# Performance work log

Measured on AMD Instinct MI355X. Metric: run time of the kernel, lower is better.

## Reference

```python
import math
import jax, jax.numpy as jnp
from jax import lax

D_MODEL = 2048
BATCH = 8
SEQ = 2048
DEPTH = 1

GRID_W = 64
CTX_LEN = 256
HEAD_DIM = 128
N_HEADS = 8
N_KV_HEADS = 2
GROUP = N_HEADS // N_KV_HEADS
WINDOW = 128
BLOCK = 128
NBAND = -(-WINDOW // BLOCK)
BAND = (2 * NBAND + 1) * BLOCK
ROT_HALF = HEAD_DIM // 2
ROPE_BASE = 10000.0
SSM_WIDTH = D_MODEL // 4
SSM_GROUP = 16
SSM_GROUPS = SSM_WIDTH // SSM_GROUP
SSM_STATE = 64
D_FF = 4 * D_MODEL
Q_W = N_HEADS * HEAD_DIM
KV_W = N_KV_HEADS * HEAD_DIM
IN_COLS = Q_W + 2 * KV_W + SSM_WIDTH + 2 * D_MODEL
SPLIT_AT = (Q_W, Q_W + KV_W, Q_W + 2 * KV_W, Q_W + 2 * KV_W + SSM_WIDTH,
            Q_W + 2 * KV_W + SSM_WIDTH + D_MODEL)
ALPHA = (2.0 * DEPTH) ** 0.25
BETA = (8.0 * DEPTH) ** -0.25
LN_EPS = 1e-6
NEG_INF = -1e30


def layer_norm(x):
    xf = x.astype(jnp.float32)
    mu = jnp.mean(xf, -1, keepdims=True)
    var = jnp.mean(jnp.square(xf - mu), -1, keepdims=True)
    return ((xf - mu) * lax.rsqrt(var + LN_EPS)).astype(x.dtype)


def post_norm(x, g, b):
    return layer_norm(x) * g + b


def axial_rope_tables(n_tokens):
    rows = n_tokens // GRID_W
    row = jnp.repeat(jnp.arange(rows), GRID_W)
    col = jnp.tile(jnp.arange(GRID_W), rows)
    n_freq = ROT_HALF // 2
    freqs = ROPE_BASE ** (-jnp.arange(n_freq, dtype=jnp.float32) / n_freq)
    ang_r = row.astype(jnp.float32)[:, None] * freqs
    ang_c = col.astype(jnp.float32)[:, None] * freqs
    ang = jnp.concatenate([ang_r, ang_r, ang_c, ang_c], -1)
    return jnp.cos(ang), jnp.sin(ang)


def rotate_axial(x):
    h = ROT_HALF // 2
    a, b = x[..., :ROT_HALF], x[..., ROT_HALF:]
    return jnp.concatenate([-a[..., h:], a[..., :h], -b[..., h:], b[..., :h]], -1)


def apply_rope(x, cos, sin):
    cos = cos[:, None, :].astype(x.dtype)
    sin = sin[:, None, :].astype(x.dtype)
    return x * cos + rotate_axial(x) * sin


def windowed_gqa_latent(q, k, v, k_ctx, v_ctx, sink):
    bsz, n_tok = q.shape[0], q.shape[1]
    n_ctx = k_ctx.shape[1]
    nb = n_tok // BLOCK
    scale = HEAD_DIM ** -0.5
    qb = q.reshape(bsz, nb, BLOCK, N_KV_HEADS, GROUP, HEAD_DIM)

    def band(t):
        tp = jnp.pad(t, ((0, 0), (NBAND * BLOCK, NBAND * BLOCK), (0, 0), (0, 0)))
        tp = tp.reshape(bsz, nb + 2 * NBAND, BLOCK, N_KV_HEADS, HEAD_DIM)
        return jnp.concatenate([tp[:, j:j + nb] for j in range(2 * NBAND + 1)], axis=2)

    kb, vb = band(k), band(v)
    q_pos = jnp.arange(n_tok).reshape(nb, BLOCK)
    k_pos = (jnp.arange(nb)[:, None] - NBAND) * BLOCK + jnp.arange(BAND)[None, :]
    valid = ((jnp.abs(q_pos[:, :, None] - k_pos[:, None, :]) <= WINDOW)
             & (k_pos >= 0)[:, None, :] & (k_pos < n_tok)[:, None, :])
    s_loc = jnp.einsum('bnqkgd,bnjkd->bnkgqj', qb, kb, preferred_element_type=jnp.float32) * scale
    s_loc = jnp.where(valid[None, :, None, None], s_loc, NEG_INF)
    s_ctx = jnp.einsum('bnqkgd,bckd->bnkgqc', qb, k_ctx, preferred_element_type=jnp.float32) * scale
    s_sink = jnp.broadcast_to(sink.astype(jnp.float32).reshape(1, 1, N_KV_HEADS, GROUP, 1, 1),
                              s_loc.shape[:-1] + (1,))
    p = jax.nn.softmax(jnp.concatenate([s_loc, s_ctx, s_sink], -1), axis=-1).astype(v.dtype)
    out = (jnp.einsum('bnkgqj,bnjkd->bnqkgd', p[..., :BAND], vb)
           + jnp.einsum('bnkgqc,bckd->bnqkgd', p[..., BAND:BAND + n_ctx], v_ctx))
    return out.reshape(bsz, n_tok, Q_W)


def context_attention(q, k, v, sink):
    bsz, n_ctx = q.shape[0], q.shape[1]
    scale = HEAD_DIM ** -0.5
    qg = q.reshape(bsz, n_ctx, N_KV_HEADS, GROUP, HEAD_DIM)
    s = jnp.einsum('bqkgd,bckd->bkgqc', qg, k, preferred_element_type=jnp.float32) * scale
    s_sink = jnp.broadcast_to(sink.astype(jnp.float32).reshape(1, N_KV_HEADS, GROUP, 1, 1),
                              s.shape[:-1] + (1,))
    p = jax.nn.softmax(jnp.concatenate([s, s_sink], -1), axis=-1).astype(v.dtype)
    out = jnp.einsum('bkgqc,bckd->bqkgd', p[..., :n_ctx], v)
    return out.reshape(bsz, n_ctx, Q_W)


def s5_discretise(a_re, a_im, log_dt, b_re, b_im):
    lam = lax.complex(a_re.astype(jnp.float32), a_im.astype(jnp.float32))
    dt = jnp.exp(log_dt.astype(jnp.float32))[:, None]
    lam_bar = jnp.exp(lam * dt)
    b = lax.complex(b_re.astype(jnp.float32), b_im.astype(jnp.float32))
    b_bar = ((lam_bar - 1.0) / lam)[..., None] * b
    return lam_bar, b_bar


def _linear_recurrence(e1, e2):
    a1, b1 = e1
    a2, b2 = e2
    return a1 * a2, a2 * b1 + b2


def s5_scan(u, lam_bar, b_bar, reverse, s0=None):
    bu = jnp.einsum('blgh,gph->blgp', u, b_bar)
    if s0 is not None:
        edge = u.shape[1] - 1 if reverse else 0
        bu = bu.at[:, edge].add(lam_bar * s0)
    a = jnp.broadcast_to(lam_bar, bu.shape)
    _, s = lax.associative_scan(_linear_recurrence, (a, bu), reverse=reverse, axis=1)
    return s


def s5_readout(s, c_re, c_im):
    cmat = lax.complex(c_re.astype(jnp.float32), c_im.astype(jnp.float32))
    return jnp.real(jnp.einsum('blgp,ghp->blgh', s, cmat))


def s5_bidirectional(u_lat, u_ctx, a_re, a_im, log_dt, b_re, b_im, c_re, c_im, d_skip, need_ctx):
    ul = u_lat.astype(jnp.float32).reshape(u_lat.shape[0], u_lat.shape[1], SSM_GROUPS, SSM_GROUP)
    uc = u_ctx.astype(jnp.float32).reshape(u_ctx.shape[0], u_ctx.shape[1], SSM_GROUPS, SSM_GROUP)
    dsk = d_skip.astype(jnp.float32)
    y_lat = dsk * ul
    y_ctx = dsk * uc
    for direction, reverse in enumerate((False, True)):
        lam_bar, b_bar = s5_discretise(a_re[direction], a_im[direction], log_dt[direction],
                                       b_re[direction], b_im[direction])
        s_ctx = s5_scan(uc, lam_bar, b_bar, reverse)
        s_init = s_ctx[:, 0] if reverse else s_ctx[:, -1]
        s_lat = s5_scan(ul, lam_bar, b_bar, reverse, s_init)
        y_lat = y_lat + s5_readout(s_lat, c_re[direction], c_im[direction])
        if need_ctx:
            y_ctx = y_ctx + s5_readout(s_ctx, c_re[direction], c_im[direction])
    y_lat = y_lat.reshape(u_lat.shape).astype(u_lat.dtype)
    y_ctx = y_ctx.reshape(u_ctx.shape).astype(u_ctx.dtype) if need_ctx else None
    return y_lat, y_ctx


def gelu_glu(y, w_glu):
    z = jax.nn.gelu(y) @ w_glu
    return z[..., :SSM_WIDTH] * jax.nn.sigmoid(z[..., SSM_WIDTH:])


def hybrid_mixer(h_lat, h_ctx, w_in, attn_sink, a_re, a_im, log_dt, b_re, b_im, c_re, c_im, d_skip,
                 w_glu, w_attn_up, w_ssm_up, w_out, need_ctx):
    q_l, k_l, v_l, u_l, ga_l, gs_l = jnp.split(h_lat @ w_in, SPLIT_AT, axis=-1)
    q_c, k_c, v_c, u_c, ga_c, gs_c = jnp.split(h_ctx @ w_in, SPLIT_AT, axis=-1)

    def heads(t, n):
        return t.reshape(t.shape[0], t.shape[1], n, HEAD_DIM)

    cos, sin = axial_rope_tables(h_lat.shape[1])
    q_l = apply_rope(heads(q_l, N_HEADS), cos, sin)
    k_l = apply_rope(heads(k_l, N_KV_HEADS), cos, sin)
    k_c, v_c = heads(k_c, N_KV_HEADS), heads(v_c, N_KV_HEADS)
    attn_l = windowed_gqa_latent(q_l, k_l, heads(v_l, N_KV_HEADS), k_c, v_c, attn_sink)
    ssm_l, ssm_c = s5_bidirectional(u_l, u_c, a_re, a_im, log_dt, b_re, b_im, c_re, c_im, d_skip, need_ctx)

    def merge(attn, ssm, ga, gs):
        attn_d = attn @ w_attn_up
        ssm_d = gelu_glu(ssm, w_glu) @ w_ssm_up
        return (jax.nn.sigmoid(ga) * attn_d + jax.nn.sigmoid(gs) * ssm_d) @ w_out

    y_lat = merge(attn_l, ssm_l, ga_l, gs_l)
    y_ctx = None
    if need_ctx:
        attn_c = context_attention(heads(q_c, N_HEADS), k_c, v_c, attn_sink)
        y_ctx = merge(attn_c, ssm_c, ga_c, gs_c)
    return y_lat, y_ctx


def squared_relu_mlp(h, w1, b1, w2, b2):
    return jnp.square(jax.nn.relu(h @ w1 + b1)) @ w2 + b2


def setup_inputs(seed: int = 0) -> dict:
    key = jax.random.key(seed)
    ks = jax.random.split(key, 28)
    f32 = jnp.float32

    def nrm(k, shape, s):
        return jax.random.normal(k, shape, f32) * s

    G, P, HG = SSM_GROUPS, SSM_STATE, SSM_GROUP
    return {
        'x': nrm(ks[0], (BATCH, SEQ, D_MODEL), 1.0),
        'c': nrm(ks[1], (BATCH, D_MODEL), 1.0),
        'ctx': nrm(ks[2], (BATCH, CTX_LEN, D_MODEL), 1.0),
        'c_ctx': nrm(ks[3], (D_MODEL,), 1.0),
        'w_ada': nrm(ks[4], (DEPTH, D_MODEL, 6 * D_MODEL), D_MODEL ** -0.5),
        'b_ada': nrm(ks[5], (DEPTH, 6 * D_MODEL), 0.01),
        'w_in': nrm(ks[6], (DEPTH, D_MODEL, IN_COLS), D_MODEL ** -0.5),
        'attn_sink': nrm(ks[7], (DEPTH, N_HEADS), 0.5),
        'ssm_a_re': -0.5 + nrm(ks[8], (DEPTH, 2, G, P), 0.01),
        'ssm_a_im': jnp.pi * jnp.arange(P, dtype=f32) + nrm(ks[9], (DEPTH, 2, G, P), 0.01),
        'ssm_log_dt': jax.random.uniform(ks[10], (DEPTH, 2, G), f32, math.log(1e-3), math.log(1e-1)),
        'ssm_b_re': nrm(ks[11], (DEPTH, 2, G, P, HG), (2 * HG) ** -0.5),
        'ssm_b_im': nrm(ks[12], (DEPTH, 2, G, P, HG), (2 * HG) ** -0.5),
        'ssm_c_re': nrm(ks[13], (DEPTH, 2, G, HG, P), P ** -0.5),
        'ssm_c_im': nrm(ks[14], (DEPTH, 2, G, HG, P), P ** -0.5),
        'ssm_d': nrm(ks[15], (DEPTH, G, HG), 0.5),
        'w_glu': nrm(ks[16], (DEPTH, SSM_WIDTH, 2 * SSM_WIDTH), SSM_WIDTH ** -0.5),
        'w_attn_up': nrm(ks[17], (DEPTH, Q_W, D_MODEL), Q_W ** -0.5),
        'w_ssm_up': nrm(ks[18], (DEPTH, SSM_WIDTH, D_MODEL), SSM_WIDTH ** -0.5),
        'w_out': nrm(ks[19], (DEPTH, D_MODEL, D_MODEL), BETA * D_MODEL ** -0.5),
        'ln_mix_g': 1.0 + nrm(ks[20], (DEPTH, D_MODEL), 0.01),
        'ln_mix_b': nrm(ks[21], (DEPTH, D_MODEL), 0.01),
        'w_mlp1': nrm(ks[22], (DEPTH, D_MODEL, D_FF), D_MODEL ** -0.5),
        'b_mlp1': nrm(ks[23], (DEPTH, D_FF), 0.01),
        'w_mlp2': nrm(ks[24], (DEPTH, D_FF, D_MODEL), BETA * D_FF ** -0.5),
        'b_mlp2': nrm(ks[25], (DEPTH, D_MODEL), 0.01),
        'ln_mlp_g': 1.0 + nrm(ks[26], (DEPTH, D_MODEL), 0.01),
        'ln_mlp_b': nrm(ks[27], (DEPTH, D_MODEL), 0.01),
    }


def reference(x, c, ctx, c_ctx, w_ada, b_ada, w_in, attn_sink, ssm_a_re, ssm_a_im, ssm_log_dt,
              ssm_b_re, ssm_b_im, ssm_c_re, ssm_c_im, ssm_d, w_glu, w_attn_up, w_ssm_up, w_out,
              ln_mix_g, ln_mix_b, w_mlp1, b_mlp1, w_mlp2, b_mlp2, ln_mlp_g, ln_mlp_b):
    ctx_s = ctx
    for layer in range(DEPTH):
        last = layer == DEPTH - 1
# ... rest of the reference not shown
```

## Files before the change

### kernel.hip

```cpp
#include <hip/hip_runtime.h>
#include <hip/hip_cooperative_groups.h>
#include <cstdio>
#include <cstdint>
namespace cg = cooperative_groups;

#ifndef N_LAUNCH_MODE
#define N_LAUNCH_MODE 1
#endif

#ifndef PROBE_MASK
#define PROBE_MASK 0
#endif
#define LAS __attribute__((address_space(3)))
typedef unsigned short bf16_t;
typedef short bf16x8 __attribute__((ext_vector_type(8)));
typedef float f32x4 __attribute__((ext_vector_type(4)));
typedef float f32x2 __attribute__((ext_vector_type(2)));
typedef unsigned u32x4 __attribute__((ext_vector_type(4)));
typedef unsigned u32x2 __attribute__((ext_vector_type(2)));

constexpr int DM = 2048, NB = 8, SEQ = 2048, CTXL = 256, HD = 128, NH = 8;
constexpr int QW = 1024, SW = 512, INC = 6144, DFF = 8192;
constexpr int MLAT = NB * SEQ, MCTX = NB * CTXL, MALL = MLAT + MCTX;
constexpr int KROWS = SEQ + CTXL;
// ... 399 lines not shown
        if (wr == 0) PG8_BAR;
        { const int l2 = lane_id(); E(acc, cur, wr, wc, l2 & 15, l2 >> 4, lds, wid, l2); }
        if (!has_next) break;
#pragma unroll
        for (int a = 0; a < 2; ++a)
#pragma unroll
            for (int b = 0; b < 2; ++b)
#pragma unroll
                for (int m = 0; m < 4; ++m)
#pragma unroll
                    for (int n = 0; n < 2; ++n) acc[a][b][m][n] = (f32x4){0.f, 0.f, 0.f, 0.f};
        cur = nxt; cA = nA; cB = nB; ++ui;
        if (wr == 1) PG8_BAR;
    }
    PG8_WAIT_V(0);
    PG8_BAR;
#undef PG8_SA
#undef PG8_SB
#undef PG8_STAGE
#undef PG8_LDA
#undef PG8_LDB
#undef PG8_MMA
#undef PG8_WAIT_V
#undef PG8_WAIT_L
#undef PG8_BAR
#undef PG8_SCHED
}

__device__ __forceinline__ int src_col(int mode, int n) {
    if (mode == 1) { if (n >= 1280) return n; const int pos = n & 127, mm = pos >> 1, sec = pos & 1; const int i = mm + ((mm >= 32) ? 32 : 0); return (n & ~127) + i + 32 * sec; }
    if (mode == 2) { const int t = n >> 8, w = n & 255; return (w < 128) ? t * 128 + w : 512 + t * 128 + (w - 128); }
    return n;
}
__device__ __forceinline__ void p0_transpose_item(const float* W, int K, int N, bf16_t* WT, int mode, LAS float* scr, int item, int lane) {
    const int nblk = N / 32, kb = item / nblk, nb = item % nblk, k0 = 64 * kb, n0 = 32 * nb;
    const int sc = src_col(mode, n0 + (lane & 31));
#pragma unroll 8
    for (int i = 0; i < 32; ++i) { const int kk = 2 * i + (lane >> 5); scr[kk * 33 + (lane & 31)] = W[(size_t)(k0 + kk) * N + sc]; }
    LDS_WAIT(); asm volatile("" ::: "memory");
    const int c = lane & 7;
#pragma unroll
    for (int j = 0; j < 4; ++j) { const int n = (lane >> 3) + 8 * j; const LAS float* s = scr + (8 * c) * 33 + n;
        u32x4 o; o.x = pk2(s[0 * 33], s[1 * 33]); o.y = pk2(s[2 * 33], s[3 * 33]); o.z = pk2(s[4 * 33], s[5 * 33]); o.w = pk2(s[6 * 33], s[7 * 33]);
        *(u32x4*)(WT + (size_t)(n0 + n) * K + k0 + 8 * c) = o; }
    LDS_WAIT(); asm volatile("" ::: "memory");
}

__device__ __forceinline__ void ada_item(LAS unsigned char* lds, int item, int tid) {
    LAS float* scv = (LAS float*)lds;
    LAS float* red = (LAS float*)(lds + 73728);
    for (int i = tid; i < 9 * DM; i += 512) { const float v = (i < 8 * DM) ? KP->in[1][i] : KP->in[3][i - 8 * DM]; scv[i] = v / (1.f + __expf(-v)); }
    __syncthreads();
    const int cl = tid & 15, kg = tid >> 4, n0 = item * 64;
    const float* w = KP->in[4] + (size_t)(kg * 64) * 12288 + n0 + 4 * cl;
    f32x4 a[9];
#pragma unroll
    for (int m = 0; m < 9; ++m) a[m] = (f32x4){0.f, 0.f, 0.f, 0.f};
#pragma unroll 4
    for (int k = 0; k < 64; ++k) { const f32x4 wv = *(const f32x4*)(w + (size_t)k * 12288);
#pragma unroll
        for (int m = 0; m < 9; ++m) a[m] += wv * scv[m * DM + kg * 64 + k]; }
#pragma unroll
    for (int m = 0; m < 9; ++m) *(LAS f32x4*)(red + (kg * 9 + m) * 64 + 4 * cl) = a[m];
    __syncthreads();
    float* MOD = (float*)(KP->ws + WS_MOD);
    for (int i = tid; i < 9 * 64; i += 512) { const int m = i >> 6, col = i & 63; float s = KP->in[5][n0 + col];
        for (int q = 0; q < 32; ++q) s += red[(q * 9 + m) * 64 + col];
        MOD[(size_t)m * 12288 + n0 + col] = s; }
    __syncthreads();
}

__device__ __forceinline__ void s5_precompute(LAS unsigned char* lds, int g, int tid) {
    LAS float* Ere = (LAS float*)lds;
    LAS float* Eim = Ere + 2176;
    LAS float* Bre = Eim + 2176;
    LAS float* Bim = Bre + 2048;
    LAS float* Cre = Bim + 2048;
    LAS float* Cim = Cre + 2048;
    LAS float* Cf = Cim + 2048;
    float* LAMT = (float*)(KP->ws + WS_LAMT);
    if (tid < 128) {
        const int dir = tid >> 6, pp = tid & 63;
        const float are = KP->in[8][(dir * 32 + g) * 64 + pp], aim = KP->in[9][(dir * 32 + g) * 64 + pp];
        const float dt = expf(KP->in[10][dir * 32 + g]);
        const float mag = expf(are * dt); float sn, cs; sincosf(aim * dt, &sn, &cs);
        const float lr = mag * cs, li = mag * sn;
        const float nr = lr - 1.f, ni = li, den = are * are + aim * aim;
        Cf[tid * 2] = (nr * are + ni * aim) / den; Cf[tid * 2 + 1] = (ni * are - nr * aim) / den;
        float er = 1.f, ei = 0.f;
        for (int d = 0; d <= 16; ++d) { Ere[tid * 17 + d] = er; Eim[tid * 17 + d] = ei;
            if (d == 16) { LAMT[((g * 2 + dir) * 2 + 0) * 64 + pp] = er; LAMT[((g * 2 + dir) * 2 + 1) * 64 + pp] = ei; }
            const float t = er * lr - ei * li; ei = er * li + ei * lr; er = t; }
    }
    __syncthreads();
    for (int idx = tid; idx < 2048; idx += 512) { const int dir = idx >> 10, pp = (idx >> 4) & 63, h = idx & 15;
        const size_t si = ((size_t)(dir * 32 + g) * 64 + pp) * 16 + h; const float br = KP->in[11][si], bi = KP->in[12][si];
        const float cr = Cf[(dir * 64 + pp) * 2], ci = Cf[(dir * 64 + pp) * 2 + 1];
        Bre[idx] = cr * br - ci * bi; Bim[idx] = cr * bi + ci * br;
        const int hh = (idx >> 6) & 15, p2 = idx & 63; const size_t ci2 = ((size_t)(dir * 32 + g) * 16 + hh) * 64 + p2;
        Cre[idx] = KP->in[13][ci2]; Cim[idx] = KP->in[14][ci2]; }
    __syncthreads();
    bf16_t* Wm = (bf16_t*)(KP->ws + WS_WMAT) + (size_t)g * 256 * 256;
    bf16_t* Mm = (bf16_t*)(KP->ws + WS_MMAT) + (size_t)g * 256 * 512;
    for (int idx = tid; idx < 65536; idx += 512) {
        {
            const int n = idx >> 8, k = idx & 255, dir = n >> 7, ri = (n >> 6) & 1, pp = n & 63, j = k >> 4, hh = k & 15, e = dir ? j : 15 - j;
            const float er = Ere[(dir * 64 + pp) * 17 + e], ei = Eim[(dir * 64 + pp) * 17 + e], br = Bre[(dir * 64 + pp) * 16 + hh], bi = Bim[(dir * 64 + pp) * 16 + hh];
            Wm[idx] = (bf16_t)f2bf(ri ? (er * bi + ei * br) : (er * br - ei * bi));
        }
        {
            const int row = idx >> 8, t = row >> 4, hh = row & 15, cc = idx & 255, dir = cc >> 7, ri = (cc >> 6) & 1, pp = cc & 63, e = dir ? 16 - t : t + 1;
            const float er = Ere[(dir * 64 + pp) * 17 + e], ei = Eim[(dir * 64 + pp) * 17 + e], cr = Cre[(dir * 16 + hh) * 64 + pp], ci = Cim[(dir * 16 + hh) * 64 + pp];
            Mm[(size_t)row * 512 + 256 + cc] = (bf16_t)f2bf(ri ? -(cr * ei + ci * er) : (cr * er - ci * ei));
        }
    }
    if (tid < 496) {
        const int dd = tid / 16 - 15, hh = tid & 15, e = dd < 0 ? -dd : dd;
        float kv[16];
#pragma unroll
        for (int q = 0; q < 16; ++q) kv[q] = 0.f;
#pragma unroll
        for (int dir = 0; dir < 2; ++dir) {
            const bool on = dir == 0 ? (dd >= 0) : (dd <= 0);
            if (on) {
                for (int pp = 0; pp < 64; ++pp) {
                    const float er = Ere[(dir * 64 + pp) * 17 + e], ei = Eim[(dir * 64 + pp) * 17 + e], cr = Cre[(dir * 16 + hh) * 64 + pp], ci = Cim[(dir * 16 + hh) * 64 + pp];
                    const float gr = cr * er - ci * ei, gi = cr * ei + ci * er;
#pragma unroll
                    for (int q = 0; q < 16; ++q) kv[q] += gr * Bre[(dir * 64 + pp) * 16 + q] - gi * Bim[(dir * 64 + pp) * 16 + q];
                }
            }
        }
        if (dd == 0) { const float dv = KP->in[15][g * 16 + hh];
#pragma unroll
            for (int q = 0; q < 16; ++q) kv[q] += (q == hh) ? dv : 0.f; }
        u32x4 w0, w1;
        w0.x = pk2(kv[0], kv[1]); w0.y = pk2(kv[2], kv[3]); w0.z = pk2(kv[4], kv[5]); w0.w = pk2(kv[6], kv[7]);
        w1.x = pk2(kv[8], kv[9]); w1.y = pk2(kv[10], kv[11]); w1.z = pk2(kv[12], kv[13]); w1.w = pk2(kv[14], kv[15]);
        for (int t = 0; t < 16; ++t) { const int j = t - dd; if (j >= 0 && j < 16) { bf16_t* dst = Mm + (size_t)(t * 16 + hh) * 512 + j * 16; *(u32x4*)dst = w0; *(u32x4*)(dst + 8) = w1; } }
    }
    __syncthreads();
}

__device__ __forceinline__ void step_prologue(LAS unsigned char* lds, int tid) {
    const int lane = tid & 63, wave = tid >> 6;
    for (int it = blockIdx.x; it < 225; it += gridDim.x) {
        if (it < 32) s5_precompute(lds, it, tid);
        else if (it < 224) ada_item(lds, it - 32, tid);
        else { float* rope = (float*)(KP->ws + WS_ROPE);
            for (int idx = tid; idx < 2048; idx += 512) { const int pos = idx >> 5, f = idx & 31; const float fr_ = powf(10000.f, -(float)f / 32.f); const float ang = (float)pos * fr_;
                rope[idx * 2] = cosf(ang); rope[idx * 2 + 1] = sinf(ang); } }
    }
    __syncthreads();
    LAS float* scr = (LAS float*)(lds + wave * 16384);
    const int gw = blockIdx.x * 8 + wave, NGW = gridDim.x * 8;
    constexpr int I_IN = 32 * 192, I_GLU = 8 * 32, I_AUP = 16 * 64, I_SUP = 8 * 64, I_OUT = 32 * 64, I_M1 = 32 * 256, I_M2 = 128 * 64;
    constexpr int NITEMS = I_IN + I_GLU + I_AUP + I_SUP + I_OUT + I_M1 + I_M2;
    unsigned char* ws = KP->ws;
    for (int it = gw; it < NITEMS; it += NGW) {
        int r = it;
        if (r < I_IN) { p0_transpose_item(KP->in[6], DM, INC, (bf16_t*)(ws + WS_WTIN), 1, scr, r, lane); continue; } r -= I_IN;
        if (r < I_GLU) { p0_transpose_item(KP->in[16], SW, 2 * SW, (bf16_t*)(ws + WS_WTGLU), 2, scr, r, lane); continue; } r -= I_GLU;
        if (r < I_AUP) { p0_transpose_item(KP->in[17], QW, DM, (bf16_t*)(ws + WS_WTAUP), 0, scr, r, lane); continue; } r -= I_AUP;
        if (r < I_SUP) { p0_transpose_item(KP->in[18], SW, DM, (bf16_t*)(ws + WS_WTSUP), 0, scr, r, lane); continue; } r -= I_SUP;
        if (r < I_OUT) { p0_transpose_item(KP->in[19], DM, DM, (bf16_t*)(ws + WS_WTOUT), 0, scr, r, lane); continue; } r -= I_OUT;
        if (r < I_M1) { p0_transpose_item(KP->in[22], DM, DFF, (bf16_t*)(ws + WS_WTM1), 0, scr, r, lane); continue; } r -= I_M1;
        p0_transpose_item(KP->in[24], DFF, DM, (bf16_t*)(ws + WS_WTM2), 0, scr, r, lane);
    }
}

__device__ __forceinline__ void ln_stats(const f32x4 (&v)[8], float& mean, float& rstd) {
    float s = 0.f;
#pragma unroll
    for (int j = 0; j < 8; ++j) s += (v[j][0] + v[j][1]) + (v[j][2] + v[j][3]);
    mean = wave_sum(s) * (1.f / DM); float q = 0.f;
#pragma unroll
    for (int j = 0; j < 8; ++j) { const f32x4 d = v[j] - mean; q += (d[0] * d[0] + d[1] * d[1]) + (d[2] * d[2] + d[3] * d[3]); }
    rstd = rsqrtf(wave_sum(q) * (1.f / DM) + LN_EPS);
}
__device__ __forceinline__ void step_ln1(int tid) {
    const int lane = tid & 63, gw = blockIdx.x * 8 + (tid >> 6), NGW = gridDim.x * 8;
    const float* MOD = (const float*)(KP->ws + WS_MOD); bf16_t* H = (bf16_t*)(KP->ws + WS_HALL);
    for (int r = gw; r < MALL; r += NGW) {
        const float* src = (r < MLAT) ? KP->in[0] + (size_t)r * DM : KP->in[2] + (size_t)(r - MLAT) * DM;
        const float* md = MOD + (size_t)((r < MLAT) ? (r >> 11) : 8) * 12288;
        f32x4 v[8];
#pragma unroll
        for (int j = 0; j < 8; ++j) v[j] = *(const f32x4*)(src + 4 * (lane + 64 * j));
        float mean, rstd; ln_stats(v, mean, rstd);
#pragma unroll
        for (int j = 0; j < 8; ++j) { const int c = 4 * (lane + 64 * j); const f32x4 sh = *(const f32x4*)(md + c), sc = *(const f32x4*)(md + DM + c);
            const f32x4 o = (v[j] - mean) * rstd * (sc + 1.f) + sh;
            u32x2 w; w.x = cvt_pk_bf16(o[0], o[1]); w.y = cvt_pk_bf16(o[2], o[3]); *(u32x2*)(H + (size_t)r * DM + c) = w; }
    }
}
__device__ __forceinline__ void step_ln2(int tid) {
    const int lane = tid & 63, gw = blockIdx.x * 8 + (tid >> 6), NGW = gridDim.x * 8;
    const float* MOD = (const float*)(KP->ws + WS_MOD); bf16_t* H = (bf16_t*)(KP->ws + WS_H2);
    const float* lg = KP->in[20]; const float* lb = KP->in[21];
    for (int r = gw; r < MLAT; r += NGW) {
        float* row = KP->out + (size_t)r * DM; const float* md = MOD + (size_t)(r >> 11) * 12288;
        f32x4 v[8];
#pragma unroll
        for (int j = 0; j < 8; ++j) v[j] = *(const f32x4*)(row + 4 * (lane + 64 * j));
        float mean, rstd; ln_stats(v, mean, rstd);
#pragma unroll
        for (int j = 0; j < 8; ++j) { const int c = 4 * (lane + 64 * j); v[j] = (v[j] - mean) * rstd * *(const f32x4*)(lg + c) + *(const f32x4*)(lb + c); *(f32x4*)(row + c) = v[j]; }
        ln_stats(v, mean, rstd);
#pragma unroll
        for (int j = 0; j < 8; ++j) { const int c = 4 * (lane + 64 * j); const f32x4 sh = *(const f32x4*)(md + 3 * DM + c), sc = *(const f32x4*)(md + 4 * DM + c);
            const f32x4 o = (v[j] - mean) * rstd * (sc + 1.f) + sh;
            u32x2 w; w.x = cvt_pk_bf16(o[0], o[1]); w.y = cvt_pk_bf16(o[2], o[3]); *(u32x2*)(H + (size_t)r * DM + c) = w; }
    }
}
__device__ __forceinline__ void step_ln3(int tid) {
    const int lane = tid & 63, gw = blockIdx.x * 8 + (tid >> 6), NGW = gridDim.x * 8;
    const float* lg = KP->in[26]; const float* lb = KP->in[27];
    for (int r = gw; r < MLAT; r += NGW) {
        float* row = KP->out + (size_t)r * DM;
        f32x4 v[8];
#pragma unroll
        for (int j = 0; j < 8; ++j) v[j] = *(const f32x4*)(row + 4 * (lane + 64 * j));
        float mean, rstd; ln_stats(v, mean, rstd);
#pragma unroll
        for (int j = 0; j < 8; ++j) { const int c = 4 * (lane + 64 * j); *(f32x4*)(row + c) = (v[j] - mean) * rstd * *(const f32x4*)(lg + c) + *(const f32x4*)(lb + c); }
    }
}

constexpr int KS_PITCH = 272, VT_PITCH = 144, VT_OFF = 64 * KS_PITCH;
__device__ __forceinline__ void step_attn(LAS unsigned char* lds, int tid) {
    const int w = tid >> 6, lane = tid & 63, fr = lane & 15, fq = lane >> 4;
    const bf16_t* Qb = (const bf16_t*)(KP->ws + WS_QB); const bf16_t* Kb = (const bf16_t*)(KP->ws + WS_KB); const bf16_t* Vtg = (const bf16_t*)(KP->ws + WS_VT);
    bf16_t* AO = (bf16_t*)(KP->ws + WS_ATTN);
    for (int item = blockIdx.x; item < 512; item += gridDim.x) {
        const int hp = item & 1, n = (item >> 1) & 15, kvh = (item >> 5) & 1, b = item >> 6;
        const int head = kvh * 4 + hp * 2 + (w >> 2);
        const int q0 = n * 128 + (w & 3) * 32;
        bf16x8 qf[2][4];
#pragma unroll
        for (int qb = 0; qb < 2; ++qb)
#pragma unroll
            for (int ks = 0; ks < 4; ++ks) qf[qb][ks] = *(const bf16x8*)(Qb + (size_t)(b * SEQ + q0 + 16 * qb + fr) * QW + head * HD + 32 * ks + 8 * fq);
        const float sk = KP->in[7][head] * LOG2E;
        float m_[2] = {sk, sk}, l_[2]; l_[0] = l_[1] = (fq == 0) ? 1.f : 0.f;
        f32x4 o[2][8];
#pragma unroll
        for (int qb = 0; qb < 2; ++qb)
#pragma unroll
            for (int db = 0; db < 8; ++db) o[qb][db] = (f32x4){0.f, 0.f, 0.f, 0.f};
        const int tb_lo = (n == 0) ? 2 : 0, tb_hi = (n == 15) ? 4 : 6, nbt = tb_hi - tb_lo, ntile = nbt + 4;
        const bf16_t* kbase = Kb + (size_t)b * KROWS * 256 + kvh * HD;
        const bf16_t* vbase = Vtg + (size_t)(b * 2 + kvh) * HD * KROWS;
        u32x4 kr[2], vr[2];
        {   const int krow0 = 128 * (n - 1) + 64 * tb_lo;
#pragma unroll
            for (int i = 0; i < 2; ++i) { const int c = tid + 512 * i; kr[i] = *(const u32x4*)(kbase + (size_t)(krow0 + (c >> 4)) * 256 + (c & 15) * 8);
                vr[i] = *(const u32x4*)(vbase + (size_t)(c >> 3) * KROWS + krow0 + (c & 7) * 8); } }
        for (int t = 0; t < ntile; ++t) {
            __syncthreads();
#pragma unroll
            for (int i = 0; i < 2; ++i) { const int c = tid + 512 * i; *(LAS u32x4*)(lds + (c >> 4) * KS_PITCH + (c & 15) * 16) = kr[i];
                *(LAS u32x4*)(lds + VT_OFF + (c >> 3) * VT_PITCH + (c & 7) * 16) = vr[i]; }
            __syncthreads();
            const bool band = t < nbt;
            const int kp0 = band ? 128 * (n - 1) + 64 * (tb_lo + t) : 0;
            if (t + 1 < ntile) { const int t1 = t + 1; const int krow0 = (t1 < nbt) ? 128 * (n - 1) + 64 * (tb_lo + t1) : SEQ + 64 * (t1 - nbt);
#pragma unroll
                for (int i = 0; i < 2; ++i) { const int c = tid + 512 * i; kr[i] = *(const u32x4*)(kbase + (size_t)(krow0 + (c >> 4)) * 256 + (c & 15) * 8);
                    vr[i] = *(const u32x4*)(vbase + (size_t)(c >> 3) * KROWS + krow0 + (c & 7) * 8); } }
            if (band && (kp0 + 63 < q0 - 128 || kp0 > q0 + 31 + 128)) continue;
            f32x4 s[4][2];
#pragma unroll
            for (int kb = 0; kb < 4; ++kb)
#pragma unroll
                for (int qb = 0; qb < 2; ++qb) s[kb][qb] = (f32x4){0.f, 0.f, 0.f, 0.f};
#pragma unroll
            for (int kb = 0; kb < 4; ++kb)
#pragma unroll
                for (int ks = 0; ks < 4; ++ks) { const bf16x8 kf = *(const LAS bf16x8*)(lds + (16 * kb + fr) * KS_PITCH + (32 * ks + 8 * fq) * 2);
#pragma unroll
                    for (int qb = 0; qb < 2; ++qb) s[kb][qb] = __builtin_amdgcn_mfma_f32_16x16x32_bf16(kf, qf[qb][ks], s[kb][qb], 0, 0, 0); }
            if (band) {
#pragma unroll
                for (int kb = 0; kb < 4; ++kb)
#pragma unroll
                    for (int qb = 0; qb < 2; ++qb)
#pragma unroll
                        for (int r = 0; r < 4; ++r) { const int dq = (q0 + 16 * qb + fr) - (kp0 + 16 * kb + 4 * fq + r); if (dq > 128 || dq < -128) s[kb][qb][r] = -1e30f; }
            }
            bf16x8 pa[2][2];
#pragma unroll
            for (int qb = 0; qb < 2; ++qb) {
                float mx = s[0][qb][0];
#pragma unroll
                for (int kb = 0; kb < 4; ++kb)
#pragma unroll
                    for (int r = 0; r < 4; ++r) mx = fmaxf(mx, s[kb][qb][r]);
                mx = fmaxf(mx, __shfl_xor(mx, 16)); mx = fmaxf(mx, __shfl_xor(mx, 32));
                const float mn = fmaxf(m_[qb], mx), alpha = exp2f(m_[qb] - mn); m_[qb] = mn;
                float rs = 0.f;
#pragma unroll
                for (int kb = 0; kb < 4; ++kb)
#pragma unroll
                    for (int r = 0; r < 4; ++r) { const float pv = exp2f(s[kb][qb][r] - mn); rs += pv; s[kb][qb][r] = pv; }
                l_[qb] = l_[qb] * alpha + rs;
#pragma unroll
                for (int r = 0; r < 4; ++r) { const float ar = __shfl(alpha, 4 * fq + r);
#pragma unroll
                    for (int db = 0; db < 8; ++db) o[qb][db][r] *= ar; }
#pragma unroll
                for (int kk = 0; kk < 2; ++kk) { u32x4 w4; w4.x = cvt_pk_bf16(s[2 * kk][qb][0], s[2 * kk][qb][1]); w4.y = cvt_pk_bf16(s[2 * kk][qb][2], s[2 * kk][qb][3]);
                    w4.z = cvt_pk_bf16(s[2 * kk + 1][qb][0], s[2 * kk + 1][qb][1]); w4.w = cvt_pk_bf16(s[2 * kk + 1][qb][2], s[2 * kk + 1][qb][3]);
                    pa[qb][kk] = __builtin_bit_cast(bf16x8, w4); }
            }
#pragma unroll
            for (int kk = 0; kk < 2; ++kk)
#pragma unroll
                for (int db = 0; db < 8; ++db) { const LAS unsigned char* vp = lds + VT_OFF + (16 * db + fr) * VT_PITCH + (32 * kk + 4 * fq) * 2;
                    const u32x2 lo = *(const LAS u32x2*)vp, hi = *(const LAS u32x2*)(vp + 32);
                    u32x4 v4; v4.x = lo.x; v4.y = lo.y; v4.z = hi.x; v4.w = hi.y; const bf16x8 vf = __builtin_bit_cast(bf16x8, v4);
#pragma unroll
                    for (int qb = 0; qb < 2; ++qb) o[qb][db] = __builtin_amdgcn_mfma_f32_16x16x32_bf16(pa[qb][kk], vf, o[qb][db], 0, 0, 0); }
        }
#pragma unroll
        for (int qb = 0; qb < 2; ++qb) { float lt = l_[qb]; lt += __shfl_xor(lt, 16); lt += __shfl_xor(lt, 32); const float inv = 1.f / lt;
#pragma unroll
            for (int r = 0; r < 4; ++r) { const float ir = __shfl(inv, 4 * fq + r); bf16_t* dst = AO + (size_t)(b * SEQ + q0 + 16 * qb + 4 * fq + r) * QW + head * HD + fr;
#pragma unroll
                for (int db = 0; db < 8; ++db) dst[16 * db] = (bf16_t)f2bf(o[qb][db][r] * ir); } }
    }
    __syncthreads();
}

__device__ __forceinline__ void step_scan(int tid) {
    if (tid >= 128) return;
    const int idx = blockIdx.x * 128 + tid; if (idx >= 32768) return;
    const int pp = idx & 63, dir = (idx >> 6) & 1, b = (idx >> 7) & 7, g = idx >> 10;
    const float* LAMT = (const float*)(KP->ws + WS_LAMT);
    const float lr = LAMT[((g * 2 + dir) * 2 + 0) * 64 + pp], li = LAMT[((g * 2 + dir) * 2 + 1) * 64 + pp];
    const float* SL = (const float*)(KP->ws + WS_SLOC) + (size_t)g * S5ROWS * 256 + dir * 128 + pp;
    bf16_t* U = (bf16_t*)(KP->ws + WS_U) + (size_t)g * S5ROWS * 512 + 256 + dir * 128 + pp;
    float sr = 0.f, si = 0.f;
    for (int c0 = 0; c0 < 144; c0 += 16) {
        float xr[16], xi[16];
#pragma unroll
        for (int q = 0; q < 16; ++q) { const int s = c0 + q; int row;
            if (s < 16) row = 1024 + b * 16 + (dir ? 15 - s : s); else row = b * 128 + (dir ? 127 - (s - 16) : (s - 16));
            xr[q] = SL[(size_t)row * 256]; xi[q] = SL[(size_t)row * 256 + 64]; }
#pragma unroll
        for (int q = 0; q < 16; ++q) { const int s = c0 + q;
            if (s >= 16) { const int row = b * 128 + (dir ? 127 - (s - 16) : (s - 16)); U[(size_t)row * 512] = (bf16_t)f2bf(sr); U[(size_t)row * 512 + 64] = (bf16_t)f2bf(si); }
            const float t = lr * sr - li * si + xr[q]; si = lr * si + li * sr + xi[q]; sr = t; }
    }
}

constexpr size_t WS_BAR = 0;
__device__ __forceinline__ void grid_bar(unsigned* ctr, unsigned target, bool leader) {
    asm volatile("s_waitcnt vmcnt(0)" ::: "memory");
    __syncthreads();
    if (leader) {
        __builtin_amdgcn_fence(__ATOMIC_RELEASE, "agent");
        asm volatile("s_waitcnt vmcnt(0)" ::: "memory");
        __hip_atomic_fetch_add(ctr, 1u, __ATOMIC_RELAXED, __HIP_MEMORY_SCOPE_AGENT);
        while (__hip_atomic_load(ctr, __ATOMIC_RELAXED, __HIP_MEMORY_SCOPE_AGENT) < target) __builtin_amdgcn_s_sleep(1);
        __builtin_amdgcn_fence(__ATOMIC_ACQUIRE, "agent");
        asm volatile("s_waitcnt vmcnt(0)" ::: "memory");
    }
    __syncthreads();
}

__global__ void __launch_bounds__(512, 2) fwd_kernel(Params p) {
    __builtin_assume(__builtin_amdgcn_workitem_id_y() == 0); __builtin_assume(__builtin_amdgcn_workitem_id_z() == 0);
    extern __shared__ __attribute__((aligned(16))) unsigned char lds_raw[];
    LAS unsigned char* lds = (LAS unsigned char*)lds_raw;
    unsigned char* ws = KP->ws;
    const int G = gridDim.x, c = blockIdx.x, lo = KP->lo, hi = KP->hi;
    const int wave_ = __builtin_amdgcn_readfirstlane(threadIdx.x >> 6);
#define TID (wave_ * 64 + lane_id())
#define IN(k) (lo <= (k) && (k) < hi)
    unsigned nbar = 0;
#define SEAM(k) do { if (IN(k) && IN((k) + 1)) { if ((k) == 0) cg::this_grid().sync(); else { ++nbar; grid_bar((unsigned*)(ws + WS_BAR), nbar * (unsigned)G, wave_ == 0 && lane_id() == 0); } } } while (0)
#define LSEAM(k) do { if (IN(k) && IN((k) + 1)) __syncthreads(); } while (0)
#define GEMM_STEP(k, MODE, Aoff, Boff, LDA, LDB, KK, OM, NM_, NN_, NWG, PA, PB, PC, OUTP) \
    if (IN(k)) for (int rep_ = 0; rep_ <= ((PROBE_MASK >> (k)) & 1); ++rep_) { const Gemm g{(const bf16_t*)(ws + (Aoff)), (const bf16_t*)(ws + (Boff)), LDA, LDB, KK}; const Order S{OM, NM_, NN_, NWG, G, c}; \
        const Epi<MODE> E{ws, PA, PB, PC, OUTP}; gemm_phase<MODE>(lds, g, S, E, TID); }
    if (IN(0)) for (int rep_ = 0; rep_ <= ((PROBE_MASK >> 0) & 1); ++rep_) { step_prologue(lds, TID); __syncthreads(); }
    SEAM(0);
    if (IN(1)) for (int rep_ = 0; rep_ <= ((PROBE_MASK >> 1) & 1); ++rep_) { step_ln1(TID); __syncthreads(); }
    SEAM(1);
    GEMM_STEP(2, E_WIN, WS_HALL, WS_WTIN, DM, DM, DM, 1, 64, 24, 1568, nullptr, nullptr, nullptr, nullptr)
    SEAM(2);
    if (IN(3)) for (int rep_ = 0; rep_ <= ((PROBE_MASK >> 3) & 1); ++rep_) { step_attn(lds, TID); __syncthreads(); }
    LSEAM(3);
    GEMM_STEP(4, E_S5A, WS_U, WS_WMAT, 512, 256, 256, 2, 5, 1, 160, nullptr, nullptr, nullptr, nullptr)
    SEAM(4);
    if (IN(5)) for (int rep_ = 0; rep_ <= ((PROBE_MASK >> 5) & 1); ++rep_) { step_scan(TID); __syncthreads(); }
    SEAM(5);
    GEMM_STEP(6, E_S5C, WS_U, WS_MMAT, 512, 512, 512, 2, 4, 1, 128, nullptr, nullptr, nullptr, nullptr)
    SEAM(6);
    GEMM_STEP(7, E_GLU, WS_SACT, WS_WTGLU, SW, SW, SW, 0, 64, 4, 256, nullptr, nullptr, nullptr, nullptr)
    SEAM(7);
    GEMM_STEP(8, E_AUP, WS_ATTN, WS_WTAUP, QW, QW, QW, 0, 64, 8, 512, nullptr, nullptr, nullptr, nullptr)
    LSEAM(8);
    GEMM_STEP(9, E_SUP, WS_SGLU, WS_WTSUP, SW, SW, SW, 0, 64, 8, 512, nullptr, nullptr, nullptr, nullptr)
    SEAM(9);
    const bool fused = (N_LAUNCH_MODE == 1) && (G == 256);
    if (fused) { GEMM_STEP(10, E_WOUTF, WS_MERG, WS_WTOUT, DM, DM, DM, 3, 64, 8, 512, KP->in[0], KP->in[20], KP->in[21], KP->out) }
    else { GEMM_STEP(10, E_WOUT, WS_MERG, WS_WTOUT, DM, DM, DM, 0, 64, 8, 512, KP->in[0], nullptr, nullptr, KP->out) }
    SEAM(10);
    if (!fused) { if (IN(11)) step_ln2(TID);
    SEAM(11); }
    GEMM_STEP(12, E_M1, WS_H2, WS_WTM1, DM, DM, DM, 0, 64, 32, 2048, KP->in[23], nullptr, nullptr, nullptr)
    SEAM(12);
    if (fused) { GEMM_STEP(13, E_M2F, WS_HID, WS_WTM2, DFF, DFF, DFF, 3, 64, 8, 512, KP->in[25], KP->in[26], KP->in[27], KP->out) }
    else { GEMM_STEP(13, E_M2, WS_HID, WS_WTM2, DFF, DFF, DFF, 0, 64, 8, 512, KP->in[25], nullptr, nullptr, KP->out)
    SEAM(13);
    if (IN(14)) step_ln3(TID); }
#undef IN
#undef TID
#undef SEAM
#undef LSEAM
#undef GEMM_STEP
}

extern "C" void kernel_launch(void* const* d_in, const int* in_sizes, int n_in, void* d_out, int out_size, void* d_ws, size_t ws_size, hipStream_t stream) {
    static int grid = 0;
    if (grid == 0) {
        if (n_in != 28 || out_size != MLAT * DM || ws_size < WS_NEED) { fprintf(stderr, "kernel_launch: unexpected shapes (n_in %d out %d ws %zu)\n", n_in, out_size, ws_size); grid = -1; return; }
        int dev = 0, cus = 0, per_cu = 0;
        hipGetDevice(&dev); hipDeviceGetAttribute(&cus, hipDeviceAttributeMultiprocessorCount, dev);
        if (hipFuncSetAttribute((const void*)fwd_kernel, hipFuncAttributeMaxDynamicSharedMemorySize, LDS_BYTES) != hipSuccess) { fprintf(stderr, "kernel_launch: hipFuncSetAttribute failed\n"); grid = -1; return; }
        if (hipOccupancyMaxActiveBlocksPerMultiprocessor(&per_cu, (const void*)fwd_kernel, 512, LDS_BYTES) != hipSuccess || per_cu < 1) { fprintf(stderr, "kernel_launch: occupancy query gives %d\n", per_cu); (void)hipGetLastError(); per_cu = 1; }
        grid = cus;
        if (grid <= 0) grid = 256;
    }
    if (grid < 0) return;
    Params p{};
    for (int i = 0; i < 28; ++i) p.in[i] = (const float*)d_in[i];
    p.out = (float*)d_out; p.ws = (unsigned char*)d_ws;
#if N_LAUNCH_MODE == 1
    if (hipMemsetAsync((char*)d_ws + WS_BAR, 0, WS_CTL_BYTES, stream) != hipSuccess) { fprintf(stderr, "kernel_launch: memset failed\n"); return; }
    p.lo = 0; p.hi = NSTEPS;
    void* args[] = {&p};
    hipError_t e = hipLaunchCooperativeKernel((const void*)fwd_kernel, dim3(grid), dim3(512), args, LDS_BYTES, stream);
    if (e != hipSuccess) fprintf(stderr, "cooperative launch failed: %s (grid %d)\n", hipGetErrorString(e), grid);
#else
    for (int st = 0; st < NSTEPS; ++st) {
        p.lo = st; p.hi = st + 1;
        hipLaunchKernelGGL(fwd_kernel, dim3(grid), dim3(512), LDS_BYTES, stream, p);
    }
#endif
}
```

Before: 2.096 ms.

## Overlap S5 chain with attention on split CUs and defer weight conversion

In the fused 256-CU mode, the CUs are split in two. The first 128 CUs run the S5 chain (input GEMM, scan, output GEMM, GLU GEMM) and synchronise through a separate sub-barrier. The other 128 run windowed attention at four items per block. This replaces the serial attn → S5 sequence and its grid-wide barriers. Conversion of weights not needed by the first GEMM is moved so that CUs 32 and up do it after the input projection, which shortens the prologue. The scan also double-buffers its strided loads to hide latency. The risks are imbalance between the two CU halves, and that the fixed split of 128 assumes the grid size is 256.

```diff
diff --git a/kernel.hip b/kernel.hip
--- a/kernel.hip
+++ b/kernel.hip
@@ -575,12 +575,15 @@
                 rope[idx * 2] = cosf(ang); rope[idx * 2 + 1] = sinf(ang); } }
     }
     __syncthreads();
+}
+__device__ __forceinline__ void convert_weights(LAS unsigned char* lds, int tid, bool early, bool late, int gw, int NGW) {
+    const int lane = tid & 63, wave = tid >> 6;
     LAS float* scr = (LAS float*)(lds + wave * 16384);
-    const int gw = blockIdx.x * 8 + wave, NGW = gridDim.x * 8;
     constexpr int I_IN = 32 * 192, I_GLU = 8 * 32, I_AUP = 16 * 64, I_SUP = 8 * 64, I_OUT = 32 * 64, I_M1 = 32 * 256, I_M2 = 128 * 64;
-    constexpr int NITEMS = I_IN + I_GLU + I_AUP + I_SUP + I_OUT + I_M1 + I_M2;
+    constexpr int N_EARLY = I_IN + I_GLU, NITEMS = N_EARLY + I_AUP + I_SUP + I_OUT + I_M1 + I_M2;
     unsigned char* ws = KP->ws;
-    for (int it = gw; it < NITEMS; it += NGW) {
+    const int it0 = early ? 0 : N_EARLY, it1 = late ? NITEMS : N_EARLY;
+    for (int it = it0 + gw; it < it1; it += NGW) {
         int r = it;
         if (r < I_IN) { p0_transpose_item(KP->in[6], DM, INC, (bf16_t*)(ws + WS_WTIN), 1, scr, r, lane); continue; } r -= I_IN;
         if (r < I_GLU) { p0_transpose_item(KP->in[16], SW, 2 * SW, (bf16_t*)(ws + WS_WTGLU), 2, scr, r, lane); continue; } r -= I_GLU;
@@ -651,11 +654,12 @@
 }
 
 constexpr int KS_PITCH = 272, VT_PITCH = 144, VT_OFF = 64 * KS_PITCH;
-__device__ __forceinline__ void step_attn(LAS unsigned char* lds, int tid) {
+__device__ __forceinline__ void step_attn(LAS unsigned char* lds, int tid, int item0, int nitem, int istride) {
     const int w = tid >> 6, lane = tid & 63, fr = lane & 15, fq = lane >> 4;
     const bf16_t* Qb = (const bf16_t*)(KP->ws + WS_QB); const bf16_t* Kb = (const bf16_t*)(KP->ws + WS_KB); const bf16_t* Vtg = (const bf16_t*)(KP->ws + WS_VT);
     bf16_t* AO = (bf16_t*)(KP->ws + WS_ATTN);
-    for (int item = blockIdx.x; item < 512; item += gridDim.x) {
+    for (int it_ = 0; it_ < nitem; ++it_) {
+        const int item = item0 + it_ * istride;
         const int hp = item & 1, n = (item >> 1) & 15, kvh = (item >> 5) & 1, b = item >> 6;
         const int head = kvh * 4 + hp * 2 + (w >> 2);
         const int q0 = n * 128 + (w & 3) * 32;
@@ -755,26 +759,31 @@
     __syncthreads();
 }
 
-__device__ __forceinline__ void step_scan(int tid) {
-    if (tid >= 128) return;
-    const int idx = blockIdx.x * 128 + tid; if (idx >= 32768) return;
+__device__ __forceinline__ void step_scan(int tid, int cblk, int nblk) {
+    const int per = 32768 / nblk;
+    if (tid >= per) return;
+    const int idx = cblk * per + tid;
     const int pp = idx & 63, dir = (idx >> 6) & 1, b = (idx >> 7) & 7, g = idx >> 10;
     const float* LAMT = (const float*)(KP->ws + WS_LAMT);
     const float lr = LAMT[((g * 2 + dir) * 2 + 0) * 64 + pp], li = LAMT[((g * 2 + dir) * 2 + 1) * 64 + pp];
     const float* SL = (const float*)(KP->ws + WS_SLOC) + (size_t)g * S5ROWS * 256 + dir * 128 + pp;
     bf16_t* U = (bf16_t*)(KP->ws + WS_U) + (size_t)g * S5ROWS * 512 + 256 + dir * 128 + pp;
     float sr = 0.f, si = 0.f;
-    for (int c0 = 0; c0 < 144; c0 += 16) {
-        float xr[16], xi[16];
-#pragma unroll
-        for (int q = 0; q < 16; ++q) { const int s = c0 + q; int row;
-            if (s < 16) row = 1024 + b * 16 + (dir ? 15 - s : s); else row = b * 128 + (dir ? 127 - (s - 16) : (s - 16));
-            xr[q] = SL[(size_t)row * 256]; xi[q] = SL[(size_t)row * 256 + 64]; }
-#pragma unroll
-        for (int q = 0; q < 16; ++q) { const int s = c0 + q;
-            if (s >= 16) { const int row = b * 128 + (dir ? 127 - (s - 16) : (s - 16)); U[(size_t)row * 512] = (bf16_t)f2bf(sr); U[(size_t)row * 512 + 64] = (bf16_t)f2bf(si); }
-            const float t = lr * sr - li * si + xr[q]; si = lr * si + li * sr + xi[q]; sr = t; }
-    }
+#define SCAN_ROW(s) (((s) < 16) ? (1024 + b * 16 + (dir ? 15 - (s) : (s))) : (b * 128 + (dir ? 127 - ((s) - 16) : ((s) - 16))))
+#define SCAN_LOAD(xr, xi, c0) do { _Pragma("unroll") for (int q = 0; q < 16; ++q) { const int row = SCAN_ROW((c0) + q); xr[q] = SL[(size_t)row * 256]; xi[q] = SL[(size_t)row * 256 + 64]; } } while (0)
+#define SCAN_STEP(xr, xi, c0) do { _Pragma("unroll") for (int q = 0; q < 16; ++q) { const int s = (c0) + q; \
+        if (s >= 16) { const int row = SCAN_ROW(s); U[(size_t)row * 512] = (bf16_t)f2bf(sr); U[(size_t)row * 512 + 64] = (bf16_t)f2bf(si); } \
+        const float t = lr * sr - li * si + xr[q]; si = lr * si + li * sr + xi[q]; sr = t; } } while (0)
+    float ar[16], ai[16], br[16], bi[16];
+    SCAN_LOAD(ar, ai, 0);
+    for (int c0 = 0; c0 < 144; c0 += 32) {
+        if (c0 + 16 < 144) SCAN_LOAD(br, bi, c0 + 16);
+        SCAN_STEP(ar, ai, c0);
+        if (c0 + 16 < 144) { if (c0 + 32 < 144) SCAN_LOAD(ar, ai, c0 + 32); SCAN_STEP(br, bi, c0 + 16); }
+    }
+#undef SCAN_ROW
+#undef SCAN_LOAD
+#undef SCAN_STEP
 }
 
 constexpr size_t WS_BAR = 0;
@@ -804,30 +813,48 @@
     unsigned nbar = 0;
 #define SEAM(k) do { if (IN(k) && IN((k) + 1)) { if ((k) == 0) cg::this_grid().sync(); else { ++nbar; grid_bar((unsigned*)(ws + WS_BAR), nbar * (unsigned)G, wave_ == 0 && lane_id() == 0); } } } while (0)
 #define LSEAM(k) do { if (IN(k) && IN((k) + 1)) __syncthreads(); } while (0)
+#define GG_ G
 #define GEMM_STEP(k, MODE, Aoff, Boff, LDA, LDB, KK, OM, NM_, NN_, NWG, PA, PB, PC, OUTP) \
-    if (IN(k)) for (int rep_ = 0; rep_ <= ((PROBE_MASK >> (k)) & 1); ++rep_) { const Gemm g{(const bf16_t*)(ws + (Aoff)), (const bf16_t*)(ws + (Boff)), LDA, LDB, KK}; const Order S{OM, NM_, NN_, NWG, G, c}; \
+    if (IN(k)) for (int rep_ = 0; rep_ <= ((PROBE_MASK >> (k)) & 1); ++rep_) { const Gemm g{(const bf16_t*)(ws + (Aoff)), (const bf16_t*)(ws + (Boff)), LDA, LDB, KK}; const Order S{OM, NM_, NN_, NWG, GG_, c}; \
         const Epi<MODE> E{ws, PA, PB, PC, OUTP}; gemm_phase<MODE>(lds, g, S, E, TID); }
-    if (IN(0)) for (int rep_ = 0; rep_ <= ((PROBE_MASK >> 0) & 1); ++rep_) { step_prologue(lds, TID); __syncthreads(); }
+    const bool fused = (N_LAUNCH_MODE == 1) && (G == 256);
+    if (IN(0)) for (int rep_ = 0; rep_ <= ((PROBE_MASK >> 0) & 1); ++rep_) { step_prologue(lds, TID); convert_weights(lds, TID, true, !fused, c * 8 + wave_, G * 8); __syncthreads(); }
     SEAM(0);
     if (IN(1)) for (int rep_ = 0; rep_ <= ((PROBE_MASK >> 1) & 1); ++rep_) { step_ln1(TID); __syncthreads(); }
     SEAM(1);
     GEMM_STEP(2, E_WIN, WS_HALL, WS_WTIN, DM, DM, DM, 1, 64, 24, 1568, nullptr, nullptr, nullptr, nullptr)
+    if (fused && IN(2) && c >= 32) convert_weights(lds, TID, false, true, (c - 32) * 8 + wave_, (G - 32) * 8);
     SEAM(2);
-    if (IN(3)) for (int rep_ = 0; rep_ <= ((PROBE_MASK >> 3) & 1); ++rep_) { step_attn(lds, TID); __syncthreads(); }
-    LSEAM(3);
-    GEMM_STEP(4, E_S5A, WS_U, WS_WMAT, 512, 256, 256, 2, 5, 1, 160, nullptr, nullptr, nullptr, nullptr)
-    SEAM(4);
-    if (IN(5)) for (int rep_ = 0; rep_ <= ((PROBE_MASK >> 5) & 1); ++rep_) { step_scan(TID); __syncthreads(); }
-    SEAM(5);
-    GEMM_STEP(6, E_S5C, WS_U, WS_MMAT, 512, 512, 512, 2, 4, 1, 128, nullptr, nullptr, nullptr, nullptr)
-    SEAM(6);
-    GEMM_STEP(7, E_GLU, WS_SACT, WS_WTGLU, SW, SW, SW, 0, 64, 4, 256, nullptr, nullptr, nullptr, nullptr)
-    SEAM(7);
+    {
+        const int NC = fused ? 128 : G;
+        unsigned nsub = 0;
+#define CH_SEAM(k) do { if (IN(k) && IN((k) + 1)) { if (fused) { ++nsub; grid_bar((unsigned*)(ws + WS_BAR) + 64, nsub * (unsigned)NC, wave_ == 0 && lane_id() == 0); } \
+                                                    else { ++nbar; grid_bar((unsigned*)(ws + WS_BAR), nbar * (unsigned)G, wave_ == 0 && lane_id() == 0); } } } while (0)
+        if (c < NC) {
+#undef GG_
+#define GG_ NC
+            GEMM_STEP(4, E_S5A, WS_U, WS_WMAT, 512, 256, 256, 2, 5, 1, 160, nullptr, nullptr, nullptr, nullptr)
+            CH_SEAM(4);
+            if (IN(5)) for (int rep_ = 0; rep_ <= ((PROBE_MASK >> 5) & 1); ++rep_) { step_scan(TID, c, NC); __syncthreads(); }
+            CH_SEAM(5);
+            GEMM_STEP(6, E_S5C, WS_U, WS_MMAT, 512, 512, 512, 2, 4, 1, 128, nullptr, nullptr, nullptr, nullptr)
+            CH_SEAM(6);
+            GEMM_STEP(7, E_GLU, WS_SACT, WS_WTGLU, SW, SW, SW, 0, 64, 4, 256, nullptr, nullptr, nullptr, nullptr)
+#undef GG_
+#define GG_ G
+        }
+#undef CH_SEAM
+        if (IN(3)) for (int rep_ = 0; rep_ <= ((PROBE_MASK >> 3) & 1); ++rep_) {
+            __syncthreads();
+            if (fused) { if (c >= 128) step_attn(lds, TID, 4 * (c - 128), 4, 1); }
+            else step_attn(lds, TID, c, (512 - c + G - 1) / G, G);
+            __syncthreads(); }
+        if (hi > 8 && lo <= 7) { ++nbar; grid_bar((unsigned*)(ws + WS_BAR), nbar * (unsigned)G, wave_ == 0 && lane_id() == 0); }
+    }
     GEMM_STEP(8, E_AUP, WS_ATTN, WS_WTAUP, QW, QW, QW, 0, 64, 8, 512, nullptr, nullptr, nullptr, nullptr)
     LSEAM(8);
     GEMM_STEP(9, E_SUP, WS_SGLU, WS_WTSUP, SW, SW, SW, 0, 64, 8, 512, nullptr, nullptr, nullptr, nullptr)
     SEAM(9);
-    const bool fused = (N_LAUNCH_MODE == 1) && (G == 256);
     if (fused) { GEMM_STEP(10, E_WOUTF, WS_MERG, WS_WTOUT, DM, DM, DM, 3, 64, 8, 512, KP->in[0], KP->in[20], KP->in[21], KP->out) }
     else { GEMM_STEP(10, E_WOUT, WS_MERG, WS_WTOUT, DM, DM, DM, 0, 64, 8, 512, KP->in[0], nullptr, nullptr, KP->out) }
     SEAM(10);
@@ -844,6 +871,7 @@
 #undef SEAM
 #undef LSEAM
 #undef GEMM_STEP
+#undef GG_
 }
 
 extern "C" void kernel_launch(void* const* d_in, const int* in_sizes, int n_in, void* d_out, int out_size, void* d_ws, size_t ws_size, hipStream_t stream) {
```

After: 2.025 ms. 3.4% less time.
